# Performance work log

Measured on AMD Instinct MI355X. Metric: run time of the kernel, lower is better.

The kernel has to match this reference:

```python
import math
import jax, jax.numpy as jnp
from jax import lax

D_MODEL = 2048
BATCH = 16
SEQ = 2048
DEPTH = 1
DEC_BATCH = 128
DEC_SEQ = 1
PAST_LEN = 16384

SWA_HEADS = 16
SWA_KV_HEADS = 4
SWA_GROUP = SWA_HEADS // SWA_KV_HEADS
SWA_HEAD_DIM = 64
WINDOW = 128
SWA_BLOCK = 128
SWA_Q_DIM = SWA_HEADS * SWA_HEAD_DIM
SWA_KV_DIM = SWA_KV_HEADS * SWA_HEAD_DIM

SSD_D_INNER = D_MODEL
SSD_HEAD_DIM = 64
SSD_HEADS = SSD_D_INNER // SSD_HEAD_DIM
SSD_GROUPS = 4
SSD_HPG = SSD_HEADS // SSD_GROUPS
SSD_D_STATE = 128
SSD_CONV = 4
SSD_CHUNK = 128
SSD_CONV_CH = SSD_D_INNER + 2 * SSD_GROUPS * SSD_D_STATE

MEM_TOKENS = 256
MEM_HEADS = 4
MEM_HEAD_DIM = 256
MEM_DIM = MEM_HEADS * MEM_HEAD_DIM

N_BRANCH = 3
D_FF = ((8 * D_MODEL + 3 * 256 - 1) // (3 * 256)) * 256
EPS = 1e-6

IN_SPLITS = (SWA_Q_DIM, SWA_KV_DIM, SWA_KV_DIM, SSD_D_INNER, SSD_CONV_CH, SSD_HEADS, MEM_DIM, N_BRANCH * D_MODEL)
IN_DIM = sum(IN_SPLITS)


def _split_points(sizes):
    pts, acc = [], 0
    for s in sizes[:-1]:
        acc += s
        pts.append(acc)
    return pts


def _rmsnorm(x, g):
    xf = x.astype(jnp.float32)
    y = xf * lax.rsqrt(jnp.mean(jnp.square(xf), axis=-1, keepdims=True) + EPS)
    return (y * g.astype(jnp.float32)).astype(x.dtype)


def _alibi_slopes():
    h = jnp.arange(1, SWA_HEADS + 1, dtype=jnp.float32)
    return jnp.exp2(-8.0 * h / SWA_HEADS).reshape(SWA_KV_HEADS, SWA_GROUP)


def _in_proj(x, norm_mix, w_in, q_norm_swa, k_norm_swa, q_norm_mem):
    b, t, _ = x.shape
    h = _rmsnorm(x, norm_mix)
    q, k, v, z, xbc, dt, qm, g = jnp.split(h @ w_in, _split_points(IN_SPLITS), axis=-1)
    q = _rmsnorm(q.reshape(b, t, SWA_KV_HEADS, SWA_GROUP, SWA_HEAD_DIM), q_norm_swa)
    k = _rmsnorm(k.reshape(b, t, SWA_KV_HEADS, SWA_HEAD_DIM), k_norm_swa)
    v = v.reshape(b, t, SWA_KV_HEADS, SWA_HEAD_DIM)
    qm = _rmsnorm(qm.reshape(b, t, MEM_HEADS, MEM_HEAD_DIM), q_norm_mem)
    gates = jax.nn.sigmoid(g.astype(jnp.float32)).astype(x.dtype).reshape(b, t, N_BRANCH, D_MODEL)
    return q, k, v, z, xbc, dt, qm, gates


def _swa_attend(q, k, v, q_pos, k_pos, sinks):
    f32 = jnp.float32
    s = jnp.einsum('...qhgd,...khd->...hgqk', q, k).astype(f32) * (SWA_HEAD_DIM ** -0.5)
    dist = q_pos[..., :, None] - k_pos[..., None, :]
    allowed = (dist >= 0) & (dist <= WINDOW) & (k_pos[..., None, :] >= 0)
    dist = dist[..., None, None, :, :].astype(f32)
    allowed = allowed[..., None, None, :, :]
    s = jnp.where(allowed, s - _alibi_slopes()[:, :, None, None] * dist, -jnp.inf)
    sink = sinks.astype(f32).reshape(SWA_KV_HEADS, SWA_GROUP)[:, :, None]
    m = jnp.maximum(jnp.max(s, axis=-1), sink)
    p = jnp.exp(s - m[..., None])
    denom = jnp.sum(p, axis=-1) + jnp.exp(sink - m)
    p = p / denom[..., None]
    o = jnp.einsum('...hgqk,...khd->...qhgd', p, v.astype(f32))
    return o.astype(q.dtype)


def _swa_prompt(q, k, v, sinks):
    b, t = q.shape[:2]
    nb = t // SWA_BLOCK
    qb = q.reshape(b, nb, SWA_BLOCK, SWA_KV_HEADS, SWA_GROUP, SWA_HEAD_DIM)
    kb = k.reshape(b, nb, SWA_BLOCK, SWA_KV_HEADS, SWA_HEAD_DIM)
    vb = v.reshape(b, nb, SWA_BLOCK, SWA_KV_HEADS, SWA_HEAD_DIM)
    pad = ((0, 0), (1, 0), (0, 0), (0, 0), (0, 0))
    kcat = jnp.concatenate([jnp.pad(kb, pad)[:, :-1], kb], axis=2)
    vcat = jnp.concatenate([jnp.pad(vb, pad)[:, :-1], vb], axis=2)
    pos = jnp.arange(t, dtype=jnp.int32).reshape(nb, SWA_BLOCK)
    kpos = jnp.concatenate([pos - SWA_BLOCK, pos], axis=-1)
    o = _swa_attend(qb, kcat, vcat, pos, kpos, sinks)
    return o.reshape(b, t, SWA_Q_DIM)


def _ssd(xbc_raw, z, dt_raw, conv_buf, h0, conv_w, conv_b, dt_bias, a_log, d_skip, ssd_norm):
    f32 = jnp.float32
    b, L, _ = xbc_raw.shape
    xpad = jnp.concatenate([conv_buf.astype(f32), xbc_raw.astype(f32)], axis=1)
    conv = lax.conv_general_dilated(xpad, conv_w.astype(f32)[:, None, :], (1,), 'VALID',
                                    dimension_numbers=('NWC', 'WIO', 'NWC'),
                                    feature_group_count=SSD_CONV_CH)
    xbc = jax.nn.silu(conv + conv_b.astype(f32))
    new_conv = xpad[:, L:]
    xs, bm, cm = jnp.split(xbc, [SSD_D_INNER, SSD_D_INNER + SSD_GROUPS * SSD_D_STATE], axis=-1)
    l = SSD_CHUNK if L % SSD_CHUNK == 0 else L
    c = L // l
    x = xs.reshape(b, c, l, SSD_GROUPS, SSD_HPG, SSD_HEAD_DIM)
    bm = bm.reshape(b, c, l, SSD_GROUPS, SSD_D_STATE)
    cm = cm.reshape(b, c, l, SSD_GROUPS, SSD_D_STATE)
    dt = jax.nn.softplus(dt_raw.astype(f32) + dt_bias.astype(f32)).reshape(b, c, l, SSD_GROUPS, SSD_HPG)
    a = -jnp.exp(a_log.astype(f32)).reshape(SSD_GROUPS, SSD_HPG)
    acs = jnp.cumsum(dt * a, axis=2)
    acs_t = jnp.moveaxis(acs, 2, -1)
    dt_t = jnp.moveaxis(dt, 2, -1)
    causal = jnp.tril(jnp.ones((l, l), dtype=bool))
    decay = jnp.exp(jnp.where(causal, acs_t[..., :, None] - acs_t[..., None, :], -jnp.inf))
    cb = jnp.einsum('bclgn,bcsgn->bcgls', cm, bm)
    w_intra = cb[:, :, :, None] * decay * dt_t[..., None, :]
    y_diag = jnp.einsum('bcgrls,bcsgrp->bclgrp', w_intra, x)
    xw = x * (jnp.exp(acs[:, :, -1:] - acs) * dt)[..., None]
    states = jnp.einsum('bclgn,bclgrp->bcgrpn', bm, xw)
    chunk_decay = jnp.exp(acs[:, :, -1])

    def step(h, inp):
        dec, st = inp
        return dec[..., None, None] * h + st, h

    h_init = h0.astype(f32).reshape(b, SSD_GROUPS, SSD_HPG, SSD_HEAD_DIM, SSD_D_STATE)
    h_last, h_prev = lax.scan(step, h_init, (jnp.moveaxis(chunk_decay, 1, 0), jnp.moveaxis(states, 1, 0)))
    h_prev = jnp.moveaxis(h_prev, 0, 1)
    y_off = jnp.einsum('bclgn,bcgrpn->bclgrp', cm, h_prev) * jnp.exp(acs)[..., None]
    y = y_diag + y_off + d_skip.astype(f32).reshape(SSD_GROUPS, SSD_HPG, 1) * x
    gsz = SSD_D_INNER // SSD_GROUPS
    y = y.reshape(b, L, SSD_GROUPS, gsz) * jax.nn.silu(z.astype(f32)).reshape(b, L, SSD_GROUPS, gsz)
    y = y * lax.rsqrt(jnp.mean(jnp.square(y), axis=-1, keepdims=True) + EPS)
    y = y.reshape(b, L, SSD_D_INNER) * ssd_norm.astype(f32)
    h_out = h_last.reshape(b, SSD_HEADS, SSD_HEAD_DIM, SSD_D_STATE)
    return y.astype(z.dtype), new_conv.astype(conv_buf.dtype), h_out.astype(h0.dtype)


def _mem_kv(mem, norm_mem, w_mem_kv, k_norm_mem):
    b, m, _ = mem.shape
    k, v = jnp.split(_rmsnorm(mem, norm_mem) @ w_mem_kv, 2, axis=-1)
    k = _rmsnorm(k.reshape(b, m, MEM_HEADS, MEM_HEAD_DIM), k_norm_mem)
    return k, v.reshape(b, m, MEM_HEADS, MEM_HEAD_DIM)


def _mem_attend(q, k, v):
    b, t = q.shape[:2]
    s = jnp.einsum('bthd,bmhd->bhtm', q, k).astype(jnp.float32) * (MEM_HEAD_DIM ** -0.5)
    p = jax.nn.softmax(s, axis=-1)
    o = jnp.einsum('bhtm,bmhd->bthd', p, v.astype(jnp.float32))
    return o.reshape(b, t, MEM_DIM).astype(q.dtype)


def _merge_ffn(x, a_out, s_out, m_out, gates, w_up_swa, w_up_ssd, w_up_mem, w_out, norm_ffn, w_gate, w_up, w_down):
    merged = (gates[:, :, 0] * (a_out @ w_up_swa)
              + gates[:, :, 1] * (s_out @ w_up_ssd)
              + gates[:, :, 2] * (m_out @ w_up_mem))
    x = x + merged @ w_out
    h = _rmsnorm(x, norm_ffn)
    return x + (jax.nn.silu(h @ w_gate) * (h @ w_up)) @ w_down


def setup_inputs(seed: int = 0) -> dict:
    key = jax.random.key(seed)
    ks = iter(jax.random.split(key, 48))
    f32 = jnp.float32

    def nrm(shape, scale=1.0):
        return jax.random.normal(next(ks), shape, f32) * scale

    def gain(n):
        return 1.0 + nrm((DEPTH, n), 0.02)

    w_buf = min(WINDOW, PAST_LEN)
    dt0 = jnp.exp(jax.random.uniform(next(ks), (DEPTH, SSD_HEADS), f32, math.log(1e-3), math.log(1e-1)))
    dt_bias = dt0 + jnp.log(-jnp.expm1(-dt0))
    a_log = jnp.log(jax.random.uniform(next(ks), (DEPTH, SSD_HEADS), f32, 1.0, 16.0))
    return {
        "x_prompt": nrm((BATCH, SEQ, D_MODEL)),
        "x_sample": nrm((DEC_BATCH, DEC_SEQ, D_MODEL)),
        "cache_swa_k": nrm((DEPTH, DEC_BATCH, w_buf, SWA_KV_HEADS, SWA_HEAD_DIM)),
        "cache_swa_v": nrm((DEPTH, DEC_BATCH, w_buf, SWA_KV_HEADS, SWA_HEAD_DIM)),
        "cache_mem_k": nrm((DEPTH, DEC_BATCH, MEM_TOKENS, MEM_HEADS, MEM_HEAD_DIM)),
        "cache_mem_v": nrm((DEPTH, DEC_BATCH, MEM_TOKENS, MEM_HEADS, MEM_HEAD_DIM)),
        "state_ssm": nrm((DEPTH, DEC_BATCH, SSD_HEADS, SSD_HEAD_DIM, SSD_D_STATE), 0.1),
        "state_conv": nrm((DEPTH, DEC_BATCH, SSD_CONV - 1, SSD_CONV_CH)),
        "mem_prompt": nrm((BATCH, MEM_TOKENS, D_MODEL)),
        "norm_mix": gain(D_MODEL),
        "w_in": nrm((DEPTH, D_MODEL, IN_DIM), D_MODEL ** -0.5),
        "q_norm_swa": gain(SWA_HEAD_DIM),
        "k_norm_swa": gain(SWA_HEAD_DIM),
        "swa_sinks": nrm((DEPTH, SWA_HEADS), 0.5),
        "conv_w": nrm((DEPTH, SSD_CONV, SSD_CONV_CH), SSD_CONV ** -0.5),
        "conv_b": nrm((DEPTH, SSD_CONV_CH), 0.01),
        "dt_bias": dt_bias,
        "a_log": a_log,
        "d_skip": 1.0 + nrm((DEPTH, SSD_HEADS), 0.02),
        "ssd_norm": gain(SSD_D_INNER),
        "norm_mem": gain(D_MODEL),
        "w_mem_kv": nrm((DEPTH, D_MODEL, 2 * MEM_DIM), D_MODEL ** -0.5),
        "q_norm_mem": gain(MEM_HEAD_DIM),
        "k_norm_mem": gain(MEM_HEAD_DIM),
        "w_up_swa": nrm((DEPTH, SWA_Q_DIM, D_MODEL), SWA_Q_DIM ** -0.5),
        "w_up_ssd": nrm((DEPTH, SSD_D_INNER, D_MODEL), SSD_D_INNER ** -0.5),
        "w_up_mem": nrm((DEPTH, MEM_DIM, D_MODEL), MEM_DIM ** -0.5),
        "w_out": nrm((DEPTH, D_MODEL, D_MODEL), D_MODEL ** -0.5),
        "norm_ffn": gain(D_MODEL),
        "w_gate": nrm((DEPTH, D_MODEL, D_FF), D_MODEL ** -0.5),
        "w_up": nrm((DEPTH, D_MODEL, D_FF), D_MODEL ** -0.5),
        "w_down": nrm((DEPTH, D_FF, D_MODEL), D_FF ** -0.5),
    }


def reference(x_prompt, x_sample, cache_swa_k, cache_swa_v, cache_mem_k, cache_mem_v, state_ssm, state_conv,
              mem_prompt, norm_mix, w_in, q_norm_swa, k_norm_swa, swa_sinks, conv_w, conv_b, dt_bias, a_log,
# ... rest of the reference not shown
```

## Files before the change

### kernel.hip

```cpp
#include <hip/hip_runtime.h>
#include <hip/hip_cooperative_groups.h>
#include <cstdio>
#include <cstdint>
namespace cg = cooperative_groups;
namespace pg8 {
#define PG8_LAS __attribute__((address_space(3)))
typedef unsigned short bf16_t;
typedef short bf16x8 __attribute__((ext_vector_type(8)));
typedef float f32x4 __attribute__((ext_vector_type(4)));
typedef unsigned u32x4 __attribute__((ext_vector_type(4)));
constexpr int BM = 256, BK = 64, HALF = 128, HTB = HALF * BK * 2  , STAGE_BYTES = 8 * HTB, NXCD = 8, WGM = 8;

__host__ __device__ __forceinline__ int lds_byte(int r, int c) { const int st = (r >> 4) * 2 + (c >> 5), rr = r & 15, cc = c & 31, ob = rr * 64 + cc * 2; return st * 1024 + (ob ^ (((ob >> 9) & 1) << 5)); }
__host__ __device__ __forceinline__ void stage_rc(int b, int& R, int& C) { const int st = b / 1024, sb = b % 1024, swz = sb ^ (((sb >> 9) & 1) << 5); R = (st >> 1) * 16 + swz / 64; C = (st & 1) * 32 + (swz % 64) / 2; }
__host__ __device__ __forceinline__ int perm32(int rho) { const int n = rho >> 4, i = rho & 15; return 8 * (i >> 2) + 4 * n + (i & 3); }

struct Unit { int pm, pn; };
struct Gemm { const bf16_t* A; const bf16_t* Bt; int M, N, K; };
struct StaticOrder {
    int nM, nN, nwg, G, c;
    __host__ __device__ void init(int M, int N, int G_, int c_) { nM = M / BM; nN = N / BM; nwg = nM * nN; G = G_; c = c_; }
    __host__ __device__ bool next(int i, Unit& u) const {
        const long L = (long)i * G + c; if (L >= nwg) return false;
        int wgid = (int)L; { const int q = nwg / NXCD, r = nwg % NXCD, xcd = wgid % NXCD, off = wgid / NXCD; wgid = (xcd < r ? xcd * (q + 1) : r * (q + 1) + (xcd - r) * q) + off; }
// ... 141 lines not shown
typedef unsigned v2u __attribute__((ext_vector_type(2)));

constexpr int DM = 2048, SEQ = 2048, NBATCH = 16, MP = NBATCH * SEQ, MS = 128, MTOK = MP + MS, MPAD = 33024;
constexpr int NA = 7936, NG = 6144, NIN = 14080, DFF = 5632, CONVCH = 3072;
constexpr int CQ = 0, CK = 1024, CV = 1280, CZ = 1536, CXBC = 3584, CDT = 6656, CQM = 6912;
constexpr float EPS = 1e-6f;
constexpr int LDS_BYTES = 147456;

constexpr size_t O_YP = 0, O_YS = O_YP + (size_t)MP * DM, O_PK = O_YS + (size_t)MS * DM, O_PV = O_PK + 524288, O_PMK = O_PV + 524288, O_PMV = O_PMK + 4194304,
                 O_PSSM = O_PMV + 4194304, O_PCONV = O_PSSM + 4194304, O_SK = O_PCONV + 147456, O_SV = O_SK + 4194304, O_SSSM = O_SV + 4194304, O_SCONV = O_SSSM + 33554432,
                 O_END = O_SCONV + 1179648;
constexpr size_t WS_WIN = 0, WS_WM = WS_WIN + (size_t)NIN * 2048 * 2, WS_WSWA = WS_WM + 2048u * 2048 * 2, WS_WSSD = WS_WSWA + 2048u * 1024 * 2, WS_WMEM = WS_WSSD + 2048u * 2048 * 2,
                 WS_WOUT = WS_WMEM + 2048u * 1024 * 2, WS_WGU = WS_WOUT + 2048u * 2048 * 2, WS_WD = WS_WGU + (size_t)2 * DFF * 2048 * 2, WS_XB = WS_WD + (size_t)2048 * DFF * 2,
                 WS_MB = WS_XB + (size_t)MPAD * 2048 * 2, WS_MKV = WS_MB + 4096u * 2048 * 2, WS_BIG = WS_MKV + 4096u * 2048 * 2, WS_MO = WS_BIG + (size_t)MPAD * NA * 2,
                 WS_DT = WS_MO + (size_t)MPAD * 1024 * 2, WS_SSQ = WS_DT + (size_t)MPAD * 32 * 4, WS_RS1 = WS_SSQ + (size_t)MPAD * 32 * 4, WS_RSM = WS_RS1 + (size_t)MPAD * 4,
                 WS_PART = WS_RSM + 4096u * 4, WS_END = WS_PART + (size_t)MPAD * 32 * 4;
constexpr size_t BIG_ACT = 0, BIG_X1B = (size_t)MPAD * DFF * 2;
static_assert(BIG_X1B + (size_t)MPAD * 2048 * 2 <= (size_t)MPAD * NA * 2, "big overlay");
constexpr size_t YP_AO = 0, YP_SO = (size_t)MPAD * 1024 * 2;
static_assert(YP_SO + (size_t)MPAD * 2048 * 2 <= (size_t)MP * DM * 4, "AO/SO fit in y_prompt");

struct KP { const float* in[32]; float* out; unsigned char* ws; int ph_lo, ph_hi; };

__device__ __forceinline__ float bf2f(unsigned v) { return __uint_as_float(v << 16); }
__device__ __forceinline__ unsigned f2bf(float f) { unsigned u = __float_as_uint(f); return (u + 0x7fffu + ((u >> 16) & 1u)) >> 16; }
__device__ __forceinline__ unsigned pk2(float lo, float hi) { return f2bf(lo) | (f2bf(hi) << 16); }
__device__ __forceinline__ float lo16(unsigned w) { return __uint_as_float(w << 16); }
__device__ __forceinline__ float hi16(unsigned w) { return __uint_as_float(w & 0xffff0000u); }
__device__ __forceinline__ float sigmoidf_(float x) { return 1.0f / (1.0f + __expf(-x)); }
__device__ __forceinline__ float siluf_(float x) { return x / (1.0f + __expf(-x)); }
__device__ __forceinline__ float wave_sum(float v) {
// ... 148 lines not shown
}
__device__ __forceinline__ void row_to_bf16(const float* xrow, bf16* orow, float* rs, int lane) {
    f32x4 v[8]; float s = 0.f;
#pragma unroll
    for (int j = 0; j < 8; ++j) { v[j] = *((const f32x4*)xrow + lane + 64 * j); s += (v[j][0] * v[j][0] + v[j][1] * v[j][1]) + (v[j][2] * v[j][2] + v[j][3] * v[j][3]); }
    s = wave_sum(s);
    if (lane == 0) *rs = rsqrtf(s * (1.0f / DM) + EPS);
#pragma unroll
    for (int j = 0; j < 8; ++j) { v2u w; w.x = pk2(v[j][0], v[j][1]); w.y = pk2(v[j][2], v[j][3]); *((v2u*)orow + lane + 64 * j) = w; }
}
__device__ __forceinline__ void prologue(const KP& p, LAS unsigned char* lds) {
    const int tid = threadIdx.x, lane = tid & 63, wave = tid >> 6;
    const int gw = blockIdx.x * 8 + wave, NGW = gridDim.x * 8;
    unsigned char* ws = p.ws;
    LAS float* scr = (LAS float*)(lds + wave * 8448);
    constexpr int I_IN = 32 * 433, I_G = 32 * 176, I_D = 88 * 64, I_M = 32 * 64, I_S = 16 * 64;
    constexpr int NITEMS = I_IN + 2 * I_G + I_D + I_M + I_S + I_M + I_S + I_M;
    for (int it = gw; it < NITEMS; it += NGW) {
        int r = it;
        if (r < I_IN) { tr_item(p.in[10], 2048, 13856, (bf16*)(ws + WS_WIN), p.in[9], 1, scr, r, lane); continue; } r -= I_IN;
        if (r < I_G) { tr_item(p.in[29], 2048, DFF, (bf16*)(ws + WS_WGU), p.in[28], 2, scr, r, lane); continue; } r -= I_G;
        if (r < I_G) { tr_item(p.in[30], 2048, DFF, (bf16*)(ws + WS_WGU), p.in[28], 3, scr, r, lane); continue; } r -= I_G;
        if (r < I_D) { tr_item(p.in[31], DFF, 2048, (bf16*)(ws + WS_WD), nullptr, 0, scr, r, lane); continue; } r -= I_D;
        if (r < I_M) { tr_item(p.in[21], 2048, 2048, (bf16*)(ws + WS_WM), p.in[20], 0, scr, r, lane); continue; } r -= I_M;
        if (r < I_S) { tr_item(p.in[24], 1024, 2048, (bf16*)(ws + WS_WSWA), nullptr, 0, scr, r, lane); continue; } r -= I_S;
        if (r < I_M) { tr_item(p.in[25], 2048, 2048, (bf16*)(ws + WS_WSSD), p.in[19], 0, scr, r, lane); continue; } r -= I_M;
        if (r < I_S) { tr_item(p.in[26], 1024, 2048, (bf16*)(ws + WS_WMEM), nullptr, 0, scr, r, lane); continue; } r -= I_S;
        tr_item(p.in[27], 2048, 2048, (bf16*)(ws + WS_WOUT), nullptr, 0, scr, r, lane);
    }
    { v4u* z = (v4u*)((bf16*)(ws + WS_WIN) + (size_t)6688 * 2048); const int nz = 224 * 2048 / 8; const v4u zero = {0u, 0u, 0u, 0u};
      for (int i = blockIdx.x * 512 + tid; i < nz; i += gridDim.x * 512) z[i] = zero; }
    bf16* XB = (bf16*)(ws + WS_XB); float* RS1 = (float*)(ws + WS_RS1);
    for (int r = gw; r < MPAD; r += NGW) {
        if (r < MTOK) { const float* src = r < MP ? p.in[0] + (size_t)r * DM : p.in[1] + (size_t)(r - MP) * DM; row_to_bf16(src, XB + (size_t)r * DM, RS1 + r, lane); }
        else { const v2u zero = {0u, 0u};
#pragma unroll
            for (int j = 0; j < 8; ++j) *((v2u*)(XB + (size_t)r * DM) + lane + 64 * j) = zero;
            if (lane == 0) RS1[r] = 0.f; }
    }
    bf16* MB = (bf16*)(ws + WS_MB); float* RSM = (float*)(ws + WS_RSM);
    for (int r = gw; r < 4096; r += NGW) row_to_bf16(p.in[8] + (size_t)r * DM, MB + (size_t)r * DM, RSM + r, lane);
}

#define LDSP(T, off) ((LAS T*)(lds + (off)))

__device__ __forceinline__ void swa_prompt_item(const KP& p, LAS unsigned char* lds, int item) {
    const int tid = threadIdx.x, lane = tid & 63, w = tid >> 6, fr = lane & 15, fq = lane >> 4;
    const int h = item & 15, blk = (item >> 4) & 15, b = item >> 8, kvh = h >> 2;
    LAS bf16* Qs = LDSP(bf16, 0);
    LAS bf16* Ks = LDSP(bf16, 18432);
    LAS bf16* Vt = LDSP(bf16, 57600);
    LAS bf16* Ps = LDSP(bf16, 93440) + w * (16 * 168);
    const bf16* PA = (const bf16*)(p.ws + WS_BIG);
    bf16* AO = (bf16*)((unsigned char*)(p.out + O_YP) + YP_AO);
    const float* qw = p.in[11]; const float* kw = p.in[12];
    {
// ... 196 lines not shown
#pragma unroll
        for (int nt = 0; nt < 4; ++nt) o[nt] = (f32x4){0.f, 0.f, 0.f, 0.f};
#pragma unroll
        for (int ks = 0; ks < 8; ++ks) { const bf16x8 a = *(LAS bf16x8*)(Ps + fr * 264 + ks * 32 + fq * 8);
#pragma unroll
            for (int nt = 0; nt < 4; ++nt) { const bf16x8 bv = *(LAS bf16x8*)(Vt + (nt * 16 + fr) * 264 + ks * 32 + fq * 8); o[nt] = mfma16(a, bv, o[nt]); } }
#pragma unroll
        for (int j = 0; j < 4; ++j) { bf16* dst = MO + (size_t)(b * SEQ + qt * 128 + 16 * w + fq * 4 + j) * 1024 + h * 256 + dc * 64 + fr;
#pragma unroll
            for (int nt = 0; nt < 4; ++nt) dst[nt * 16] = (bf16)f2bf(o[nt][j]); }
        __syncthreads();
    }
}

__device__ __forceinline__ float softplusf_(float x) { return x > 20.f ? x : log1pf(__expf(x)); }
__device__ __forceinline__ void ssd_prompt_item(const KP& p, LAS unsigned char* lds, int item) {
    const int tid = threadIdx.x, lane = tid & 63, w = tid >> 6, fr = lane & 15, fq = lane >> 4;
    const int head = item & 31, b = item >> 5, g = head >> 3;
    LAS bf16* Xt = LDSP(bf16, 0);
    LAS bf16* Bs = LDSP(bf16, 17408);
    LAS bf16* Cs = LDSP(bf16, 52224);
    LAS bf16* Ws = LDSP(bf16, 87040) + w * (16 * 136);
    LAS bf16* Hs = LDSP(bf16, 121856);
    LAS float* dtv = LDSP(float, 139264); LAS float* acs = LDSP(float, 139776); LAS float* das = LDSP(float, 140288);
    const bf16* PA = (const bf16*)(p.ws + WS_BIG);
    const float* DT = (const float*)(p.ws + WS_DT);
    float* SSQ = (float*)(p.ws + WS_SSQ);
    bf16* SO = (bf16*)((unsigned char*)(p.out + O_YP) + YP_SO);
    const float dtb = p.in[16][head], Aneg = -__expf(p.in[17][head]), Dh = p.in[18][head];
    const int cgp = tid % 40, tr = tid / 40;
    const int ch0 = cgp < 8 ? head * 64 + cgp * 8 : (cgp < 24 ? 2048 + g * 128 + (cgp - 8) * 8 : 2560 + g * 128 + (cgp - 24) * 8);
    float cw0[8], cw1[8], cw2[8], cw3[8], cbv[8];
    if (tid < 320) {
#pragma unroll
        for (int e = 0; e < 8; ++e) { cw0[e] = p.in[14][0 * CONVCH + ch0 + e]; cw1[e] = p.in[14][1 * CONVCH + ch0 + e]; cw2[e] = p.in[14][2 * CONVCH + ch0 + e]; cw3[e] = p.in[14][3 * CONVCH + ch0 + e]; cbv[e] = p.in[15][ch0 + e]; }
    }
    f32x4 hst[4];
#pragma unroll
    for (int i = 0; i < 4; ++i) hst[i] = (f32x4){0.f, 0.f, 0.f, 0.f};
    const int pt = w & 3, nb0 = (w >> 2) * 4;
    for (int c = 0; c < 16; ++c) {
        const int t0 = c * 128;
        if (tid < 320) {
            const int l0 = tr * 16;
            const bf16* src = PA + (size_t)(b * SEQ) * NA + CXBC + ch0;
            float r0[8], r1[8], r2[8];
            {   const int ta = t0 + l0 - 3;
                v4u z0 = {0u, 0u, 0u, 0u}, z1 = z0, z2 = z0;
                if (ta >= 0) z0 = *(const v4u*)(src + (size_t)ta * NA);
                if (ta + 1 >= 0) z1 = *(const v4u*)(src + (size_t)(ta + 1) * NA);
                if (ta + 2 >= 0) z2 = *(const v4u*)(src + (size_t)(ta + 2) * NA);
                UNPACK8(z0, r0); UNPACK8(z1, r1); UNPACK8(z2, r2); }
#pragma unroll 4
            for (int l = 0; l < 16; ++l) {
                const v4u zc = *(const v4u*)(src + (size_t)(t0 + l0 + l) * NA);
                float cur[8], ov[8]; UNPACK8(zc, cur);
#pragma unroll
                for (int e = 0; e < 8; ++e) { const float v = cw0[e] * r0[e] + cw1[e] * r1[e] + cw2[e] * r2[e] + cw3[e] * cur[e] + cbv[e]; ov[e] = siluf_(v); r0[e] = r1[e]; r1[e] = r2[e]; r2[e] = cur[e]; }
                if (cgp < 8) {
#pragma unroll
                    for (int e = 0; e < 8; ++e) Xt[(cgp * 8 + e) * 136 + l0 + l] = (bf16)f2bf(ov[e]);
                } else {
                    v4u o; o.x = pk2(ov[0], ov[1]); o.y = pk2(ov[2], ov[3]); o.z = pk2(ov[4], ov[5]); o.w = pk2(ov[6], ov[7]);
                    if (cgp < 24) *(LAS v4u*)(Bs + (l0 + l) * 136 + (cgp - 8) * 8) = o; else *(LAS v4u*)(Cs + (l0 + l) * 136 + (cgp - 24) * 8) = o;
                }
            }
        } else if (tid < 448) {
            const int l = tid - 320;
            const float dt = softplusf_(DT[(size_t)(b * SEQ + t0 + l) * 32 + head] + dtb);
            dtv[l] = dt; das[l] = dt * Aneg;
        }
#pragma unroll
        for (int i = 0; i < 4; ++i)
#pragma unroll
            for (int j = 0; j < 4; ++j) Hs[(pt * 16 + fq * 4 + j) * 136 + (nb0 + i) * 16 + fr] = (bf16)f2bf(hst[i][j]);
        __syncthreads();
        if (w == 0) { const float a0 = das[2 * lane], a1 = das[2 * lane + 1]; float s = a0 + a1;
#pragma unroll
            for (int off = 1; off < 64; off <<= 1) { const float t = __shfl_up(s, off); if (lane >= off) s += t; }
            acs[2 * lane + 1] = s; acs[2 * lane] = s - a1; }
        __syncthreads();
        bf16x8 ac[4];
#pragma unroll
        for (int ks = 0; ks < 4; ++ks) ac[ks] = *(LAS bf16x8*)(Cs + (16 * w + fr) * 136 + ks * 32 + fq * 8);
        f32x4 yo[4], yd[4];
#pragma unroll
        for (int nt = 0; nt < 4; ++nt) { yo[nt] = (f32x4){0.f, 0.f, 0.f, 0.f}; yd[nt] = (f32x4){0.f, 0.f, 0.f, 0.f};
#pragma unroll
            for (int ks = 0; ks < 4; ++ks) { const bf16x8 bh = *(LAS bf16x8*)(Hs + (nt * 16 + fr) * 136 + ks * 32 + fq * 8); yo[nt] = mfma16(ac[ks], bh, yo[nt]); } }
        float al[4];
// ... 15 lines not shown
        }
        asm volatile("s_waitcnt lgkmcnt(0)" ::: "memory");
#pragma unroll
        for (int ks = 0; ks < 4; ++ks) {
            if (2 * ks <= w) { const bf16x8 aw = *(LAS bf16x8*)(Ws + fr * 136 + ks * 32 + fq * 8);
#pragma unroll
                for (int nt = 0; nt < 4; ++nt) { const bf16x8 bx = *(LAS bf16x8*)(Xt + (nt * 16 + fr) * 136 + ks * 32 + fq * 8); yd[nt] = mfma16(aw, bx, yd[nt]); } }
        }
#pragma unroll
        for (int j = 0; j < 4; ++j) {
            const int l = 16 * w + fq * 4 + j; const size_t tok = (size_t)(b * SEQ + t0 + l); const float el = __expf(al[j]);
            float ss = 0.f;
#pragma unroll
            for (int nt = 0; nt < 4; ++nt) { const int pp = nt * 16 + fr; const float xv = bf2f(Xt[pp * 136 + l]);
                const float y = yd[nt][j] + el * yo[nt][j] + Dh * xv;
                const float zv = bf2f(PA[tok * NA + CZ + head * 64 + pp]);
                const float yz = y * siluf_(zv); ss += yz * yz; SO[tok * 2048 + head * 64 + pp] = (bf16)f2bf(yz); }
            ss += __shfl_xor(ss, 1); ss += __shfl_xor(ss, 2); ss += __shfl_xor(ss, 4); ss += __shfl_xor(ss, 8);
            if (fr == 0) SSQ[tok * 32 + head] = ss;
        }
        const float aL = acs[127];
        f32x4 st[4];
#pragma unroll
        for (int i = 0; i < 4; ++i) st[i] = (f32x4){0.f, 0.f, 0.f, 0.f};
#pragma unroll
        for (int ks = 0; ks < 4; ++ks) {
            const bf16x8 ax = *(LAS bf16x8*)(Xt + (pt * 16 + fr) * 136 + ks * 32 + fq * 8);
            float coef[8];
#pragma unroll
            for (int e = 0; e < 8; ++e) { const int l = ks * 32 + fq * 8 + e; coef[e] = __expf(aL - acs[l]) * dtv[l]; }
#pragma unroll
            for (int i = 0; i < 4; ++i) { const int n = (nb0 + i) * 16 + fr;
                float v[8];
#pragma unroll
                for (int e = 0; e < 8; ++e) v[e] = bf2f(Bs[(ks * 32 + fq * 8 + e) * 136 + n]) * coef[e];
                v4u pw; pw.x = pk2(v[0], v[1]); pw.y = pk2(v[2], v[3]); pw.z = pk2(v[4], v[5]); pw.w = pk2(v[6], v[7]);
                const bf16x8 bb = __builtin_bit_cast(bf16x8, pw);
                st[i] = mfma16(ax, bb, st[i]); }
        }
        const float eL = __expf(aL);
#pragma unroll
        for (int i = 0; i < 4; ++i) hst[i] = hst[i] * eL + st[i];
        __syncthreads();
    }
#pragma unroll
    for (int i = 0; i < 4; ++i)
#pragma unroll
        for (int j = 0; j < 4; ++j) p.out[O_PSSM + ((size_t)(b * 32 + head) * 64 + pt * 16 + fq * 4 + j) * 128 + (nb0 + i) * 16 + fr] = hst[i][j];
    if (tid < 24) { const int j = tid >> 3, cc = tid & 7; const v4u z = *(const v4u*)(PA + (size_t)(b * SEQ + SEQ - 3 + j) * NA + CXBC + head * 64 + cc * 8); float t[8]; UNPACK8(z, t);
        float* d = p.out + O_PCONV + (size_t)(b * 3 + j) * CONVCH + head * 64 + cc * 8; *(f32x4*)d = (f32x4){t[0], t[1], t[2], t[3]}; *(f32x4*)(d + 4) = (f32x4){t[4], t[5], t[6], t[7]}; }
    if ((head & 7) == 0 && tid >= 32 && tid < 128) { const int idx = tid - 32, j = idx >> 5, cc = idx & 31;
        const int ch = cc < 16 ? 2048 + g * 128 + cc * 8 : 2560 + g * 128 + (cc - 16) * 8;
        const v4u z = *(const v4u*)(PA + (size_t)(b * SEQ + SEQ - 3 + j) * NA + CXBC + ch); float t[8]; UNPACK8(z, t);
        float* d = p.out + O_PCONV + (size_t)(b * 3 + j) * CONVCH + ch; *(f32x4*)d = (f32x4){t[0], t[1], t[2], t[3]}; *(f32x4*)(d + 4) = (f32x4){t[4], t[5], t[6], t[7]}; }
}

__device__ __forceinline__ void ssd_decode_item(const KP& p, LAS unsigned char* lds, int item) {
    const int tid = threadIdx.x, lane = tid & 63;
    const int head = item & 31, b = item >> 5, g = head >> 3;
    const size_t tok = (size_t)(MP + b);
    LAS float* xs = LDSP(float, 0); LAS float* Bv = LDSP(float, 256); LAS float* Cv = LDSP(float, 768); LAS float* red = LDSP(float, 1280);
    const bf16* PA = (const bf16*)(p.ws + WS_BIG);
    const float* DT = (const float*)(p.ws + WS_DT);
    float* SSQ = (float*)(p.ws + WS_SSQ);
    bf16* SO = (bf16*)((unsigned char*)(p.out + O_YP) + YP_SO);
    if (tid < 320) {
        const int ch = tid < 64 ? head * 64 + tid : (tid < 192 ? 2048 + g * 128 + (tid - 64) : 2560 + g * 128 + (tid - 192));
        const float raw = bf2f(PA[tok * NA + CXBC + ch]);
        const float s0 = p.in[7][(size_t)(b * 3 + 0) * CONVCH + ch], s1 = p.in[7][(size_t)(b * 3 + 1) * CONVCH + ch], s2 = p.in[7][(size_t)(b * 3 + 2) * CONVCH + ch];
// ... 125 lines not shown
            const float rs = rsqrtf(((a[0] + a[1]) + (a[2] + a[3]) + (c[0] + c[1]) + (c[2] + c[3])) * (1.0f / 512.0f) + EPS);
            v4u* ptr = (v4u*)(SO + (size_t)r * 2048 + it * 512 + lane * 8);
            const v4u z = *ptr; float t[8]; UNPACK8(z, t);
            v4u o; o.x = pk2(t[0] * rs, t[1] * rs); o.y = pk2(t[2] * rs, t[3] * rs); o.z = pk2(t[4] * rs, t[5] * rs); o.w = pk2(t[6] * rs, t[7] * rs);
            *ptr = o;
        }
    }
    bf16* AO = (bf16*)((unsigned char*)(p.out + O_YP) + YP_AO); bf16* MO = (bf16*)(p.ws + WS_MO);
    const v4u zero = {0u, 0u, 0u, 0u};
    for (int i = blockIdx.x * 512 + tid; i < (MPAD - MTOK) * 256; i += gridDim.x * 512) *((v4u*)(SO + (size_t)MTOK * 2048) + i) = zero;
    for (int i = blockIdx.x * 512 + tid; i < (MPAD - MTOK) * 128; i += gridDim.x * 512) { *((v4u*)(AO + (size_t)MTOK * 1024) + i) = zero; *((v4u*)(MO + (size_t)MTOK * 1024) + i) = zero; }
}


#ifndef NO_SSDP
#define ITEM_SSDP ssd_prompt_item(p, lds, it);
#else
#define ITEM_SSDP
#endif
#ifndef NO_MEMP
#define ITEM_MEMP mem_prompt_item(p, lds, it);
#else
#define ITEM_MEMP
#endif
#ifndef NO_SWAP
#define ITEM_SWAP swa_prompt_item(p, lds, it);
#else
#define ITEM_SWAP
#endif
#ifndef NO_SSDD
#define ITEM_SSDD ssd_decode_item(p, lds, it);
#else
#define ITEM_SSDD
#endif
#ifndef NO_MEMD
#define ITEM_MEMD mem_decode_item(p, lds, it);
#else
#define ITEM_MEMD
#endif
#ifndef NO_SWAD
#define ITEM_SWAD swa_decode_item(p, lds, it);
#else
#define ITEM_SWAD
#endif
#define GEMM(EpiT, Eobj, Aptr, Bptr, M_, N_, K_, cid) do { pg8::Gemm g_{(const pg8::bf16_t*)(Aptr), (const pg8::bf16_t*)(Bptr), M_, N_, K_}; pg8::StaticOrder S_; S_.init(M_, N_, (int)gridDim.x, (cid)); \
    pg8::gemm_phase<EpiT, pg8::StaticOrder, PG8_ALIGN, PG8_SP2>(lds, g_, S_, Eobj); } while (0)

__global__ void __launch_bounds__(512, 2) mega(KP p) {
    extern __shared__ __attribute__((aligned(16))) unsigned char lds_raw[];
    LAS unsigned char* lds = (LAS unsigned char*)lds_raw;
    cg::grid_group grid = cg::this_grid();
    unsigned char* ws = p.ws;
    const int lo = p.ph_lo, hi = p.ph_hi;
#define IN(k) (lo <= (k) && (k) < hi)
#define SEAM(k) do { if (IN(k) && IN((k) + 1)) grid.sync(); } while (0)
    bf16* XB = (bf16*)(ws + WS_XB); bf16* MG = XB;
    bf16* PA = (bf16*)(ws + WS_BIG); bf16* GATES = PA; bf16* ACT = (bf16*)(ws + WS_BIG + BIG_ACT); bf16* X1B = (bf16*)(ws + WS_BIG + BIG_X1B);
    bf16* AO = (bf16*)((unsigned char*)(p.out + O_YP) + YP_AO); bf16* SO = (bf16*)((unsigned char*)(p.out + O_YP) + YP_SO); bf16* MO = (bf16*)(ws + WS_MO);
    float* RS1 = (float*)(ws + WS_RS1); float* RSM = (float*)(ws + WS_RSM); float* PART = (float*)(ws + WS_PART);
    const int bid = (int)blockIdx.x;

    if (IN(0)) { prologue(p, lds); __syncthreads(); }
    SEAM(0);
    if (IN(1)) {
        EpiProj<0> E1{PA, NA, RS1, (float*)(ws + WS_DT), CDT, 32, 32};
        GEMM(EpiProj<0>, E1, XB, ws + WS_WIN, MPAD, NA, 2048, bid);
        EpiProj<0> E2{(bf16*)(ws + WS_MKV), 2048, RSM, p.out + O_PMV, 1024, 1024, 1024};
        GEMM(EpiProj<0>, E2, ws + WS_MB, ws + WS_WM, 4096, 2048, 2048, (int)gridDim.x - 1 - bid);
    }
    SEAM(1);
    if (IN(2)) {
        const int G_ = (int)gridDim.x;
        for (int it = bid; it < 512; it += G_) { ITEM_SSDP }
        for (int it = bid; it < 1024; it += G_) { ITEM_MEMP }
        for (int it = bid; it < 4096; it += G_) { ITEM_SWAP }
        for (int it = bid; it < 4096; it += G_) { ITEM_SSDD }
        for (int it = bid; it < 512; it += G_) { ITEM_MEMD }
        for (int it = bid; it < 512; it += G_) { ITEM_SWAD }
    }
    SEAM(2);
    if (IN(3)) {
        ssd_norm_pass(p);
        __syncthreads();
        EpiProj<1> E{GATES, NG, RS1, nullptr, 0, 0, 0};
        GEMM(EpiProj<1>, E, XB, ws + WS_WIN + (size_t)NA * 2048 * 2, MPAD, NG, 2048, bid);
    }
    SEAM(3);
    if (IN(4)) {
        EpiMerge<0> Ea{MG, GATES};
        GEMM(EpiMerge<0>, Ea, AO, ws + WS_WSWA, MPAD, 2048, 1024, bid);
        EpiMerge<1> Eb{MG, GATES + 4096};
        GEMM(EpiMerge<1>, Eb, MO, ws + WS_WMEM, MPAD, 2048, 1024, bid);
        EpiMerge<1> Ec{MG, GATES + 2048};
        GEMM(EpiMerge<1>, Ec, SO, ws + WS_WSSD, MPAD, 2048, 2048, bid);
    }
    SEAM(4);
    if (IN(5)) {
        EpiWout E{p.in[0], p.in[1], p.out + O_YP, p.out + O_YS, X1B, PART};
        GEMM(EpiWout, E, MG, ws + WS_WOUT, MPAD, 2048, 2048, bid);
    }
    SEAM(5);
    if (IN(6)) {
        EpiFfnUp E{PART, ACT};
        GEMM(EpiFfnUp, E, X1B, ws + WS_WGU, MPAD, 2 * DFF, 2048, bid);
    }
    SEAM(6);
    if (IN(7)) {
        EpiDown E{p.out + O_YP, p.out + O_YS};
        GEMM(EpiDown, E, ACT, ws + WS_WD, MPAD, 2048, DFF, bid);
    }
#undef IN
#undef SEAM
}

#ifndef N_LAUNCHES
#define N_LAUNCHES 1
#endif
// ... 25 lines not shown
```

Measured before the change: 6.890 ms.

## Hoist SSD causal conv into grid-wide prepass and prefetch SSD chunk inputs

Moves the depthwise causal conv+SiLU out of the per-head SSD prompt item into a separate grid-wide prepass that writes conv outputs to workspace, with a grid sync before the SSD prompt items. The SSD item now prefetches the next chunk's B/C/x/dt from global into registers, reads z into registers early, and uses LDS transpose reads for the B operand of the state MFMA. It also defers FFN weight transposition to phase 3 (reusing the FFN weight region for conv B/C output) and remaps SSD item order per XCD. This trades an extra global round trip and a grid barrier for removing redundant conv work across heads and better overlap. It also adds repetition macros for profiling.

```diff
diff --git a/kernel.hip b/kernel.hip
--- a/kernel.hip
+++ b/kernel.hip
@@ -179,7 +179,10 @@
                  WS_WOUT = WS_WMEM + 2048u * 1024 * 2, WS_WGU = WS_WOUT + 2048u * 2048 * 2, WS_WD = WS_WGU + (size_t)2 * DFF * 2048 * 2, WS_XB = WS_WD + (size_t)2048 * DFF * 2,
                  WS_MB = WS_XB + (size_t)MPAD * 2048 * 2, WS_MKV = WS_MB + 4096u * 2048 * 2, WS_BIG = WS_MKV + 4096u * 2048 * 2, WS_MO = WS_BIG + (size_t)MPAD * NA * 2,
                  WS_DT = WS_MO + (size_t)MPAD * 1024 * 2, WS_SSQ = WS_DT + (size_t)MPAD * 32 * 4, WS_RS1 = WS_SSQ + (size_t)MPAD * 32 * 4, WS_RSM = WS_RS1 + (size_t)MPAD * 4,
-                 WS_PART = WS_RSM + 4096u * 4, WS_END = WS_PART + (size_t)MPAD * 32 * 4;
+                 WS_PART = WS_RSM + 4096u * 4, WS_XCX = WS_PART + (size_t)MPAD * 32 * 4, WS_END = WS_XCX + (size_t)MP * 2048 * 2;
+constexpr size_t WS_XCBC = WS_WGU;
+static_assert((size_t)MP * 1024 * 2 <= WS_XB - WS_WGU, "XCbc fits");
+static_assert(WS_END <= 1073741824u, "workspace budget");
 constexpr size_t BIG_ACT = 0, BIG_X1B = (size_t)MPAD * DFF * 2;
 static_assert(BIG_X1B + (size_t)MPAD * 2048 * 2 <= (size_t)MPAD * NA * 2, "big overlay");
 constexpr size_t YP_AO = 0, YP_SO = (size_t)MPAD * 1024 * 2;
@@ -358,14 +361,11 @@
     const int gw = blockIdx.x * 8 + wave, NGW = gridDim.x * 8;
     unsigned char* ws = p.ws;
     LAS float* scr = (LAS float*)(lds + wave * 8448);
-    constexpr int I_IN = 32 * 433, I_G = 32 * 176, I_D = 88 * 64, I_M = 32 * 64, I_S = 16 * 64;
-    constexpr int NITEMS = I_IN + 2 * I_G + I_D + I_M + I_S + I_M + I_S + I_M;
+    constexpr int I_IN = 32 * 433, I_M = 32 * 64, I_S = 16 * 64;
+    constexpr int NITEMS = I_IN + I_M + I_S + I_M + I_S + I_M;
     for (int it = gw; it < NITEMS; it += NGW) {
         int r = it;
         if (r < I_IN) { tr_item(p.in[10], 2048, 13856, (bf16*)(ws + WS_WIN), p.in[9], 1, scr, r, lane); continue; } r -= I_IN;
-        if (r < I_G) { tr_item(p.in[29], 2048, DFF, (bf16*)(ws + WS_WGU), p.in[28], 2, scr, r, lane); continue; } r -= I_G;
-        if (r < I_G) { tr_item(p.in[30], 2048, DFF, (bf16*)(ws + WS_WGU), p.in[28], 3, scr, r, lane); continue; } r -= I_G;
-        if (r < I_D) { tr_item(p.in[31], DFF, 2048, (bf16*)(ws + WS_WD), nullptr, 0, scr, r, lane); continue; } r -= I_D;
         if (r < I_M) { tr_item(p.in[21], 2048, 2048, (bf16*)(ws + WS_WM), p.in[20], 0, scr, r, lane); continue; } r -= I_M;
         if (r < I_S) { tr_item(p.in[24], 1024, 2048, (bf16*)(ws + WS_WSWA), nullptr, 0, scr, r, lane); continue; } r -= I_S;
         if (r < I_M) { tr_item(p.in[25], 2048, 2048, (bf16*)(ws + WS_WSSD), p.in[19], 0, scr, r, lane); continue; } r -= I_M;
@@ -384,6 +384,55 @@
     }
     bf16* MB = (bf16*)(ws + WS_MB); float* RSM = (float*)(ws + WS_RSM);
     for (int r = gw; r < 4096; r += NGW) row_to_bf16(p.in[8] + (size_t)r * DM, MB + (size_t)r * DM, RSM + r, lane);
+}
+
+__device__ __forceinline__ void late_weights(const KP& p, LAS unsigned char* lds) {
+    const int tid = threadIdx.x, lane = tid & 63, wave = tid >> 6;
+    const int gw = blockIdx.x * 8 + wave, NGW = gridDim.x * 8;
+    unsigned char* ws = p.ws;
+    LAS float* scr = (LAS float*)(lds + wave * 8448);
+    constexpr int I_G = 32 * 176, I_D = 88 * 64;
+    for (int it = gw; it < 2 * I_G + I_D; it += NGW) {
+        int r = it;
+        if (r < I_G) { tr_item(p.in[29], 2048, DFF, (bf16*)(ws + WS_WGU), p.in[28], 2, scr, r, lane); continue; } r -= I_G;
+        if (r < I_G) { tr_item(p.in[30], 2048, DFF, (bf16*)(ws + WS_WGU), p.in[28], 3, scr, r, lane); continue; } r -= I_G;
+        tr_item(p.in[31], DFF, 2048, (bf16*)(ws + WS_WD), nullptr, 0, scr, r, lane);
+    }
+}
+__device__ __forceinline__ void conv_prepass(const KP& p) {
+    const bf16* PA = (const bf16*)(p.ws + WS_BIG);
+    bf16* XCx = (bf16*)(p.ws + WS_XCX); bf16* XCbc = (bf16*)(p.ws + WS_XCBC);
+    const int gthreads = gridDim.x * 512;
+    for (int task = blockIdx.x * 512 + threadIdx.x; task < NBATCH * 64 * 384; task += gthreads) {
+        const int cgp = task % 384, strip = (task / 384) & 63, b = task / (384 * 64);
+        const int ch0 = cgp * 8;
+        float cw0[8], cw1[8], cw2[8], cw3[8], cbv[8];
+#pragma unroll
+        for (int e = 0; e < 8; ++e) { cw0[e] = p.in[14][ch0 + e]; cw1[e] = p.in[14][CONVCH + ch0 + e]; cw2[e] = p.in[14][2 * CONVCH + ch0 + e]; cw3[e] = p.in[14][3 * CONVCH + ch0 + e]; cbv[e] = p.in[15][ch0 + e]; }
+        const bf16* src = PA + (size_t)(b * SEQ) * NA + CXBC + ch0;
+        bf16* dst = ch0 < 2048 ? XCx + (size_t)(b * SEQ) * 2048 + ch0 : XCbc + (size_t)(b * SEQ) * 1024 + (ch0 - 2048);
+        const int ldd = ch0 < 2048 ? 2048 : 1024;
+        const int t0 = strip * 32;
+        float r0[8], r1[8], r2[8];
+        {   v4u z0 = {0u, 0u, 0u, 0u}, z1 = z0, z2 = z0;
+            if (t0 > 0) { z0 = *(const v4u*)(src + (size_t)(t0 - 3) * NA); z1 = *(const v4u*)(src + (size_t)(t0 - 2) * NA); z2 = *(const v4u*)(src + (size_t)(t0 - 1) * NA); }
+            UNPACK8(z0, r0); UNPACK8(z1, r1); UNPACK8(z2, r2); }
+#pragma unroll 8
+        for (int l = 0; l < 32; ++l) {
+            const v4u zc = *(const v4u*)(src + (size_t)(t0 + l) * NA);
+            float cur[8], ov[8]; UNPACK8(zc, cur);
+#pragma unroll
+            for (int e = 0; e < 8; ++e) { const float v = cw0[e] * r0[e] + cw1[e] * r1[e] + cw2[e] * r2[e] + cw3[e] * cur[e] + cbv[e]; ov[e] = siluf_(v); r0[e] = r1[e]; r1[e] = r2[e]; r2[e] = cur[e]; }
+            v4u o; o.x = pk2(ov[0], ov[1]); o.y = pk2(ov[2], ov[3]); o.z = pk2(ov[4], ov[5]); o.w = pk2(ov[6], ov[7]);
+            *(v4u*)(dst + (size_t)(t0 + l) * ldd) = o;
+        }
+        if (strip == 63) {
+            float* d = p.out + O_PCONV + (size_t)(b * 3) * CONVCH + ch0;
+            *(f32x4*)d = (f32x4){r0[0], r0[1], r0[2], r0[3]}; *(f32x4*)(d + 4) = (f32x4){r0[4], r0[5], r0[6], r0[7]};
+            *(f32x4*)(d + CONVCH) = (f32x4){r1[0], r1[1], r1[2], r1[3]}; *(f32x4*)(d + CONVCH + 4) = (f32x4){r1[4], r1[5], r1[6], r1[7]};
+            *(f32x4*)(d + 2 * CONVCH) = (f32x4){r2[0], r2[1], r2[2], r2[3]}; *(f32x4*)(d + 2 * CONVCH + 4) = (f32x4){r2[4], r2[5], r2[6], r2[7]};
+        }
+    }
 }
 
 #define LDSP(T, off) ((LAS T*)(lds + (off)))
@@ -610,9 +659,14 @@
 }
 
 __device__ __forceinline__ float softplusf_(float x) { return x > 20.f ? x : log1pf(__expf(x)); }
-__device__ __forceinline__ void ssd_prompt_item(const KP& p, LAS unsigned char* lds, int item) {
+typedef short v4i16_t __attribute__((ext_vector_type(4)));
+__device__ __forceinline__ bf16x8 tr_frag(LAS bf16* a0, LAS bf16* a1) {
+    const v4i16_t lo = __builtin_amdgcn_ds_read_tr16_b64_v4i16((LAS v4i16_t*)a0), hi = __builtin_amdgcn_ds_read_tr16_b64_v4i16((LAS v4i16_t*)a1);
+    bf16x8 r; r[0] = lo[0]; r[1] = lo[1]; r[2] = lo[2]; r[3] = lo[3]; r[4] = hi[0]; r[5] = hi[1]; r[6] = hi[2]; r[7] = hi[3]; return r;
+}
+__device__ __forceinline__ void ssd_prompt_item(const KP& p, LAS unsigned char* lds, int b, int head) {
     const int tid = threadIdx.x, lane = tid & 63, w = tid >> 6, fr = lane & 15, fq = lane >> 4;
-    const int head = item & 31, b = item >> 5, g = head >> 3;
+    const int g = head >> 3;
     LAS bf16* Xt = LDSP(bf16, 0);
     LAS bf16* Bs = LDSP(bf16, 17408);
     LAS bf16* Cs = LDSP(bf16, 52224);
@@ -620,56 +674,50 @@
     LAS bf16* Hs = LDSP(bf16, 121856);
     LAS float* dtv = LDSP(float, 139264); LAS float* acs = LDSP(float, 139776); LAS float* das = LDSP(float, 140288);
     const bf16* PA = (const bf16*)(p.ws + WS_BIG);
+    const bf16* XCx = (const bf16*)(p.ws + WS_XCX); const bf16* XCbc = (const bf16*)(p.ws + WS_XCBC);
     const float* DT = (const float*)(p.ws + WS_DT);
     float* SSQ = (float*)(p.ws + WS_SSQ);
     bf16* SO = (bf16*)((unsigned char*)(p.out + O_YP) + YP_SO);
     const float dtb = p.in[16][head], Aneg = -__expf(p.in[17][head]), Dh = p.in[18][head];
-    const int cgp = tid % 40, tr = tid / 40;
-    const int ch0 = cgp < 8 ? head * 64 + cgp * 8 : (cgp < 24 ? 2048 + g * 128 + (cgp - 8) * 8 : 2560 + g * 128 + (cgp - 24) * 8);
-    float cw0[8], cw1[8], cw2[8], cw3[8], cbv[8];
-    if (tid < 320) {
-#pragma unroll
-        for (int e = 0; e < 8; ++e) { cw0[e] = p.in[14][0 * CONVCH + ch0 + e]; cw1[e] = p.in[14][1 * CONVCH + ch0 + e]; cw2[e] = p.in[14][2 * CONVCH + ch0 + e]; cw3[e] = p.in[14][3 * CONVCH + ch0 + e]; cbv[e] = p.in[15][ch0 + e]; }
-    }
     f32x4 hst[4];
 #pragma unroll
     for (int i = 0; i < 4; ++i) hst[i] = (f32x4){0.f, 0.f, 0.f, 0.f};
     const int pt = w & 3, nb0 = (w >> 2) * 4;
+    const bf16* srcB = XCbc + (size_t)(b * SEQ + (tid >> 4)) * 1024 + g * 128 + (tid & 15) * 8;
+    const bf16* srcX = XCx + (size_t)(b * SEQ + (tid >> 3)) * 2048 + head * 64 + (tid & 7) * 8;
+    v4u pfB[4], pfC[4], pfX[2]; float pfdt = 0.f;
+#pragma unroll
+    for (int i = 0; i < 4; ++i) { pfB[i] = *(const v4u*)(srcB + (size_t)(32 * i) * 1024); pfC[i] = *(const v4u*)(srcB + (size_t)(32 * i) * 1024 + 512); }
+#pragma unroll
+    for (int i = 0; i < 2; ++i) pfX[i] = *(const v4u*)(srcX + (size_t)(64 * i) * 2048);
+    if (tid < 128) pfdt = DT[(size_t)(b * SEQ + tid) * 32 + head];
     for (int c = 0; c < 16; ++c) {
         const int t0 = c * 128;
-        if (tid < 320) {
-            const int l0 = tr * 16;
-            const bf16* src = PA + (size_t)(b * SEQ) * NA + CXBC + ch0;
-            float r0[8], r1[8], r2[8];
-            {   const int ta = t0 + l0 - 3;
-                v4u z0 = {0u, 0u, 0u, 0u}, z1 = z0, z2 = z0;
-                if (ta >= 0) z0 = *(const v4u*)(src + (size_t)ta * NA);
-                if (ta + 1 >= 0) z1 = *(const v4u*)(src + (size_t)(ta + 1) * NA);
-                if (ta + 2 >= 0) z2 = *(const v4u*)(src + (size_t)(ta + 2) * NA);
-                UNPACK8(z0, r0); UNPACK8(z1, r1); UNPACK8(z2, r2); }
-#pragma unroll 4
-            for (int l = 0; l < 16; ++l) {
-                const v4u zc = *(const v4u*)(src + (size_t)(t0 + l0 + l) * NA);
-                float cur[8], ov[8]; UNPACK8(zc, cur);
-#pragma unroll
-                for (int e = 0; e < 8; ++e) { const float v = cw0[e] * r0[e] + cw1[e] * r1[e] + cw2[e] * r2[e] + cw3[e] * cur[e] + cbv[e]; ov[e] = siluf_(v); r0[e] = r1[e]; r1[e] = r2[e]; r2[e] = cur[e]; }
-                if (cgp < 8) {
-#pragma unroll
-                    for (int e = 0; e < 8; ++e) Xt[(cgp * 8 + e) * 136 + l0 + l] = (bf16)f2bf(ov[e]);
-                } else {
-                    v4u o; o.x = pk2(ov[0], ov[1]); o.y = pk2(ov[2], ov[3]); o.z = pk2(ov[4], ov[5]); o.w = pk2(ov[6], ov[7]);
-                    if (cgp < 24) *(LAS v4u*)(Bs + (l0 + l) * 136 + (cgp - 8) * 8) = o; else *(LAS v4u*)(Cs + (l0 + l) * 136 + (cgp - 24) * 8) = o;
-                }
-            }
-        } else if (tid < 448) {
-            const int l = tid - 320;
-            const float dt = softplusf_(DT[(size_t)(b * SEQ + t0 + l) * 32 + head] + dtb);
-            dtv[l] = dt; das[l] = dt * Aneg;
-        }
+#pragma unroll
+        for (int i = 0; i < 4; ++i) { *(LAS v4u*)(Bs + ((tid >> 4) + 32 * i) * 136 + (tid & 15) * 8) = pfB[i]; *(LAS v4u*)(Cs + ((tid >> 4) + 32 * i) * 136 + (tid & 15) * 8) = pfC[i]; }
+#pragma unroll
+        for (int i = 0; i < 2; ++i) { const int l = (tid >> 3) + 64 * i, p0 = (tid & 7) * 8;
+            Xt[(p0 + 0) * 136 + l] = (bf16)(pfX[i].x & 0xffffu); Xt[(p0 + 1) * 136 + l] = (bf16)(pfX[i].x >> 16);
+            Xt[(p0 + 2) * 136 + l] = (bf16)(pfX[i].y & 0xffffu); Xt[(p0 + 3) * 136 + l] = (bf16)(pfX[i].y >> 16);
+            Xt[(p0 + 4) * 136 + l] = (bf16)(pfX[i].z & 0xffffu); Xt[(p0 + 5) * 136 + l] = (bf16)(pfX[i].z >> 16);
+            Xt[(p0 + 6) * 136 + l] = (bf16)(pfX[i].w & 0xffffu); Xt[(p0 + 7) * 136 + l] = (bf16)(pfX[i].w >> 16); }
+        if (tid < 128) { const float dt = softplusf_(pfdt + dtb); dtv[tid] = dt; das[tid] = dt * Aneg; }
 #pragma unroll
         for (int i = 0; i < 4; ++i)
 #pragma unroll
             for (int j = 0; j < 4; ++j) Hs[(pt * 16 + fq * 4 + j) * 136 + (nb0 + i) * 16 + fr] = (bf16)f2bf(hst[i][j]);
+        unsigned short zr[16];
+#pragma unroll
+        for (int j = 0; j < 4; ++j)
+#pragma unroll
+            for (int nt = 0; nt < 4; ++nt) zr[j * 4 + nt] = PA[(size_t)(b * SEQ + t0 + 16 * w + fq * 4 + j) * NA + CZ + head * 64 + nt * 16 + fr];
+        if (c < 15) {
+#pragma unroll
+            for (int i = 0; i < 4; ++i) { pfB[i] = *(const v4u*)(srcB + (size_t)(t0 + 128 + 32 * i) * 1024); pfC[i] = *(const v4u*)(srcB + (size_t)(t0 + 128 + 32 * i) * 1024 + 512); }
+#pragma unroll
+            for (int i = 0; i < 2; ++i) pfX[i] = *(const v4u*)(srcX + (size_t)(t0 + 128 + 64 * i) * 2048);
+            if (tid < 128) pfdt = DT[(size_t)(b * SEQ + t0 + 128 + tid) * 32 + head];
+        }
         __syncthreads();
         if (w == 0) { const float a0 = das[2 * lane], a1 = das[2 * lane + 1]; float s = a0 + a1;
 #pragma unroll
@@ -715,7 +763,7 @@
 #pragma unroll
             for (int nt = 0; nt < 4; ++nt) { const int pp = nt * 16 + fr; const float xv = bf2f(Xt[pp * 136 + l]);
                 const float y = yd[nt][j] + el * yo[nt][j] + Dh * xv;
-                const float zv = bf2f(PA[tok * NA + CZ + head * 64 + pp]);
+                const float zv = bf2f(zr[j * 4 + nt]);
                 const float yz = y * siluf_(zv); ss += yz * yz; SO[tok * 2048 + head * 64 + pp] = (bf16)f2bf(yz); }
             ss += __shfl_xor(ss, 1); ss += __shfl_xor(ss, 2); ss += __shfl_xor(ss, 4); ss += __shfl_xor(ss, 8);
             if (fr == 0) SSQ[tok * 32 + head] = ss;
@@ -726,18 +774,15 @@
         for (int i = 0; i < 4; ++i) st[i] = (f32x4){0.f, 0.f, 0.f, 0.f};
 #pragma unroll
         for (int ks = 0; ks < 4; ++ks) {
-            const bf16x8 ax = *(LAS bf16x8*)(Xt + (pt * 16 + fr) * 136 + ks * 32 + fq * 8);
-            float coef[8];
-#pragma unroll
-            for (int e = 0; e < 8; ++e) { const int l = ks * 32 + fq * 8 + e; coef[e] = __expf(aL - acs[l]) * dtv[l]; }
-#pragma unroll
-            for (int i = 0; i < 4; ++i) { const int n = (nb0 + i) * 16 + fr;
-                float v[8];
-#pragma unroll
-                for (int e = 0; e < 8; ++e) v[e] = bf2f(Bs[(ks * 32 + fq * 8 + e) * 136 + n]) * coef[e];
-                v4u pw; pw.x = pk2(v[0], v[1]); pw.y = pk2(v[2], v[3]); pw.z = pk2(v[4], v[5]); pw.w = pk2(v[6], v[7]);
-                const bf16x8 bb = __builtin_bit_cast(bf16x8, pw);
-                st[i] = mfma16(ax, bb, st[i]); }
+            const v4u axr = *(LAS v4u*)(Xt + (pt * 16 + fr) * 136 + ks * 32 + fq * 8);
+            float xf[8]; UNPACK8(axr, xf);
+#pragma unroll
+            for (int e = 0; e < 8; ++e) { const int l = ks * 32 + fq * 8 + e; xf[e] *= __expf(aL - acs[l]) * dtv[l]; }
+            v4u pw; pw.x = pk2(xf[0], xf[1]); pw.y = pk2(xf[2], xf[3]); pw.z = pk2(xf[4], xf[5]); pw.w = pk2(xf[6], xf[7]);
+            const bf16x8 ax = __builtin_bit_cast(bf16x8, pw);
+            LAS bf16* tb = Bs + (ks * 32 + fq * 8 + (fr >> 2)) * 136 + (fr & 3) * 4;
+#pragma unroll
+            for (int i = 0; i < 4; ++i) { const bf16x8 bb = tr_frag(tb + (nb0 + i) * 16, tb + 4 * 136 + (nb0 + i) * 16); st[i] = mfma16(ax, bb, st[i]); }
         }
         const float eL = __expf(aL);
 #pragma unroll
@@ -748,12 +793,6 @@
     for (int i = 0; i < 4; ++i)
 #pragma unroll
         for (int j = 0; j < 4; ++j) p.out[O_PSSM + ((size_t)(b * 32 + head) * 64 + pt * 16 + fq * 4 + j) * 128 + (nb0 + i) * 16 + fr] = hst[i][j];
-    if (tid < 24) { const int j = tid >> 3, cc = tid & 7; const v4u z = *(const v4u*)(PA + (size_t)(b * SEQ + SEQ - 3 + j) * NA + CXBC + head * 64 + cc * 8); float t[8]; UNPACK8(z, t);
-        float* d = p.out + O_PCONV + (size_t)(b * 3 + j) * CONVCH + head * 64 + cc * 8; *(f32x4*)d = (f32x4){t[0], t[1], t[2], t[3]}; *(f32x4*)(d + 4) = (f32x4){t[4], t[5], t[6], t[7]}; }
-    if ((head & 7) == 0 && tid >= 32 && tid < 128) { const int idx = tid - 32, j = idx >> 5, cc = idx & 31;
-        const int ch = cc < 16 ? 2048 + g * 128 + cc * 8 : 2560 + g * 128 + (cc - 16) * 8;
-        const v4u z = *(const v4u*)(PA + (size_t)(b * SEQ + SEQ - 3 + j) * NA + CXBC + ch); float t[8]; UNPACK8(z, t);
-        float* d = p.out + O_PCONV + (size_t)(b * 3 + j) * CONVCH + ch; *(f32x4*)d = (f32x4){t[0], t[1], t[2], t[3]}; *(f32x4*)(d + 4) = (f32x4){t[4], t[5], t[6], t[7]}; }
 }
 
 __device__ __forceinline__ void ssd_decode_item(const KP& p, LAS unsigned char* lds, int item) {
@@ -909,7 +948,7 @@
 
 
 #ifndef NO_SSDP
-#define ITEM_SSDP ssd_prompt_item(p, lds, it);
+#define ITEM_SSDP { int b_, h_; if (G_ == 256) { const int xcd = bid & 7, slot = bid >> 3, gi = (slot >> 3) * 8 + xcd; b_ = (it >> 8) * 8 + (gi >> 2); h_ = (gi & 3) * 8 + (slot & 7); } else { b_ = it >> 5; h_ = it & 31; } ssd_prompt_item(p, lds, b_, h_); }
 #else
 #define ITEM_SSDP
 #endif
@@ -937,6 +976,34 @@
 #define ITEM_SWAD swa_decode_item(p, lds, it);
 #else
 #define ITEM_SWAD
+#endif
+
+#ifndef REP_P0
+#define REP_P0 1
+#endif
+#ifndef REP_P2
+#define REP_P2 1
+#endif
+#ifndef REP_SSDP
+#define REP_SSDP REP_P2
+#endif
+#ifndef REP_MEMP
+#define REP_MEMP REP_P2
+#endif
+#ifndef REP_SWAP
+#define REP_SWAP REP_P2
+#endif
+#ifndef REP_SSDD
+#define REP_SSDD REP_P2
+#endif
+#ifndef REP_MEMD
+#define REP_MEMD REP_P2
+#endif
+#ifndef REP_SWAD
+#define REP_SWAD REP_P2
+#endif
+#ifndef REP_P6
+#define REP_P6 1
 #endif
 #define GEMM(EpiT, Eobj, Aptr, Bptr, M_, N_, K_, cid) do { pg8::Gemm g_{(const pg8::bf16_t*)(Aptr), (const pg8::bf16_t*)(Bptr), M_, N_, K_}; pg8::StaticOrder S_; S_.init(M_, N_, (int)gridDim.x, (cid)); \
     pg8::gemm_phase<EpiT, pg8::StaticOrder, PG8_ALIGN, PG8_SP2>(lds, g_, S_, Eobj); } while (0)
@@ -955,7 +1022,9 @@
     float* RS1 = (float*)(ws + WS_RS1); float* RSM = (float*)(ws + WS_RSM); float* PART = (float*)(ws + WS_PART);
     const int bid = (int)blockIdx.x;
 
-    if (IN(0)) { prologue(p, lds); __syncthreads(); }
+    if (IN(0))
+_Pragma("nounroll")
+    for (int rep_ = 0; rep_ < REP_P0; ++rep_) { prologue(p, lds); __syncthreads(); }
     SEAM(0);
     if (IN(1)) {
         EpiProj<0> E1{PA, NA, RS1, (float*)(ws + WS_DT), CDT, 32, 32};
@@ -966,16 +1035,19 @@
     SEAM(1);
     if (IN(2)) {
         const int G_ = (int)gridDim.x;
-        for (int it = bid; it < 512; it += G_) { ITEM_SSDP }
-        for (int it = bid; it < 1024; it += G_) { ITEM_MEMP }
-        for (int it = bid; it < 4096; it += G_) { ITEM_SWAP }
-        for (int it = bid; it < 4096; it += G_) { ITEM_SSDD }
-        for (int it = bid; it < 512; it += G_) { ITEM_MEMD }
-        for (int it = bid; it < 512; it += G_) { ITEM_SWAD }
+        conv_prepass(p);
+        for (int it_ = bid; it_ < 1024 * REP_MEMP; it_ += G_) { const int it = it_ & 1023; ITEM_MEMP }
+        for (int it_ = bid; it_ < 4096 * REP_SWAP; it_ += G_) { const int it = it_ & 4095; ITEM_SWAP }
+        for (int it_ = bid; it_ < 4096 * REP_SSDD; it_ += G_) { const int it = it_ & 4095; ITEM_SSDD }
+        for (int it_ = bid; it_ < 512 * REP_MEMD; it_ += G_) { const int it = it_ & 511; ITEM_MEMD }
+        for (int it_ = bid; it_ < 512 * REP_SWAD; it_ += G_) { const int it = it_ & 511; ITEM_SWAD }
+        if (IN(2)) grid.sync();
+        for (int it_ = bid; it_ < 512 * REP_SSDP; it_ += G_) { const int it = it_ & 511; ITEM_SSDP }
     }
     SEAM(2);
     if (IN(3)) {
         ssd_norm_pass(p);
+        late_weights(p, lds);
         __syncthreads();
         EpiProj<1> E{GATES, NG, RS1, nullptr, 0, 0, 0};
         GEMM(EpiProj<1>, E, XB, ws + WS_WIN + (size_t)NA * 2048 * 2, MPAD, NG, 2048, bid);
@@ -995,7 +1067,9 @@
         GEMM(EpiWout, E, MG, ws + WS_WOUT, MPAD, 2048, 2048, bid);
     }
     SEAM(5);
-    if (IN(6)) {
+    if (IN(6))
+_Pragma("nounroll")
+    for (int rep_ = 0; rep_ < REP_P6; ++rep_) {
         EpiFfnUp E{PART, ACT};
         GEMM(EpiFfnUp, E, X1B, ws + WS_WGU, MPAD, 2 * DFF, 2048, bid);
     }
```

Result: faster. 6.501 ms (-5.6%).
